# Kernel optimization log

Hardware: AMD Instinct MI355X
Metric: run time of the kernel (lower is better)

## Reference

```python
import jax
import jax.numpy as jnp
from jax import lax
import numpy as np

D_MODEL = 1024
BATCH = 16
SEQ = 256
DEPTH = 4
DEC_BATCH = 4
DEC_SEQ = 1024

GRID_W = 64
N_EVEN = (DEPTH + 1) // 2
N_ODD = DEPTH // 2
N_MOD = 6
D_FF = 4 * D_MODEL
EPS = 1e-6

SSD_HEADS = 16
SSD_HEADDIM = 64
D_SSD = SSD_HEADS * SSD_HEADDIM
SSD_GROUPS = 4
D_STATE = 128
SSD_CONV_CH = D_SSD + 2 * SSD_GROUPS * D_STATE
IN_SSD = D_SSD + SSD_CONV_CH + 2 * SSD_HEADS
SSD_CHUNK = 64

RWKV_HEADS = 16
RWKV_HEAD = 64
D_RWKV = RWKV_HEADS * RWKV_HEAD
DECAY_LORA = 64
AAA_LORA = 64
GATE_LORA = 128
IN_RWKV = 3 * D_RWKV + 2 * DECAY_LORA + 2 * AAA_LORA + GATE_LORA
RWKV_LN_EPS = 64e-5

GLA_HEADS = 4
GLA_DK = 128
GLA_DV = 256
GLA_GATE_RANK = 16
GLA_TAU = 16.0
GLA_CHUNK = 16
IN_GLA = 2 * GLA_HEADS * GLA_DK + 2 * GLA_HEADS * GLA_DV + 2 * GLA_GATE_RANK

ML_HEADS = 4
ML_DK = 128
ML_DV = 256
ML_CHUNK = 64
IN_ML = 2 * ML_HEADS * ML_DK + 2 * ML_HEADS * ML_DV + 4 * ML_HEADS

IN_AB = IN_SSD + IN_RWKV
IN_CD = IN_GLA + IN_ML
D_MIX_AB = D_SSD + D_RWKV
D_MIX_CD = GLA_HEADS * GLA_DV + ML_HEADS * ML_DV


def rmsnorm(x, g):
    xf = x.astype(jnp.float32)
    y = xf * lax.rsqrt(jnp.mean(xf * xf, axis=-1, keepdims=True) + EPS)
    return y.astype(x.dtype) * g


def head_rmsnorm(x, g, n_heads):
    shp = x.shape
    y = rmsnorm(x.reshape(shp[:-1] + (n_heads, shp[-1] // n_heads)), g.reshape(n_heads, -1))
    return y.reshape(shp)


def head_layernorm(x, w, b, n_heads):
    shp = x.shape
    xf = x.reshape(shp[:-1] + (n_heads, shp[-1] // n_heads)).astype(jnp.float32)
    mu = jnp.mean(xf, axis=-1, keepdims=True)
    var = jnp.mean(jnp.square(xf - mu), axis=-1, keepdims=True)
    y = ((xf - mu) * lax.rsqrt(var + RWKV_LN_EPS)).reshape(shp).astype(x.dtype)
    return y * w + b


def short_conv(x, w, b, grid_rows):
    bsz, t, ch = x.shape
    w = w.astype(x.dtype)
    if grid_rows is None:
        y = lax.conv_general_dilated(x, w[1][:, None, :], (1,), 'SAME',
                                     dimension_numbers=('NWC', 'WIO', 'NWC'), feature_group_count=ch)
    else:
        y = lax.conv_general_dilated(x.reshape(bsz, grid_rows, GRID_W, ch), w[:, :, None, :], (1, 1), 'SAME',
                                     dimension_numbers=('NHWC', 'HWIO', 'NHWC'), feature_group_count=ch)
        y = y.reshape(bsz, t, ch)
    return y + b


def token_shift(x):
    xp = jnp.pad(x, ((0, 0), (1, 1), (0, 0)))
    return 0.5 * (xp[:, :-2] + xp[:, 2:])


def chunked_linear_scan(q, k, v, log_a, s0, chunk):
    out_dtype = v.dtype
    f32 = jnp.float32
    bsz, nh, t, _ = q.shape
    dv = v.shape[-1]
    nc = t // chunk
    q, k, v, la = (u.astype(f32).reshape(bsz, nh, nc, chunk, -1) for u in (q, k, v, log_a))
    b = jnp.cumsum(la, axis=3)
    b_last = b[:, :, :, -1:]
    causal = jnp.tril(jnp.ones((chunk, chunk), dtype=bool))
    if la.shape[-1] == 1:
        b0 = b[..., 0]
        seg = b0[..., :, None] - b0[..., None, :]
        dec = jnp.where(causal, jnp.exp(jnp.where(causal, seg, 0.0)), 0.0)
        scores = jnp.einsum('bhntk,bhnsk->bhnts', q, k) * dec
    else:
        cm = causal[:, :, None]
        seg = b[:, :, :, :, None, :] - b[:, :, :, None, :, :]
        dec = jnp.where(cm, jnp.exp(jnp.where(cm, seg, 0.0)), 0.0)
        scores = jnp.einsum('bhntk,bhnsk,bhntsk->bhnts', q, k, dec)
    o_intra = jnp.einsum('bhnts,bhnsv->bhntv', scores, v)
    ds = jnp.einsum('bhnsk,bhnsv->bhnkv', k * jnp.exp(b_last - b), v)
    g = jnp.exp(b_last[:, :, :, 0])

    def step(s, inp):
        g_c, ds_c = inp
        return g_c[..., None] * s + ds_c, s

    s_fin, s_start = lax.scan(step, s0.astype(f32), (jnp.moveaxis(g, 2, 0), jnp.moveaxis(ds, 2, 0)))
    s_start = jnp.moveaxis(s_start, 0, 2)
    o_inter = jnp.einsum('bhntk,bhnkv->bhntv', q * jnp.exp(b), s_start)
    o = (o_intra + o_inter).reshape(bsz, nh, t, dv)
    return o.astype(out_dtype), s_fin.astype(out_dtype)


def chunked_mlstm(q, k, v, i_pre, log_f, c0, n0, m0, chunk):
    out_dtype = v.dtype
    f32 = jnp.float32
    bsz, nh, t, _ = q.shape
    dv = v.shape[-1]
    nc = t // chunk
    q, k, v = (u.astype(f32).reshape(bsz, nh, nc, chunk, -1) for u in (q, k, v))
    ig, lf = (u.astype(f32).reshape(bsz, nh, nc, chunk) for u in (i_pre, log_f))
    b = jnp.cumsum(lf, axis=-1)
    causal = jnp.tril(jnp.ones((chunk, chunk), dtype=bool))
    dmat = jnp.where(causal, b[..., :, None] - b[..., None, :] + ig[..., None, :], -jnp.inf)
    lw_tail = b[..., -1:] - b + ig
    m_loc = jnp.max(lw_tail, axis=-1)
    w_tail = jnp.exp(lw_tail - m_loc[..., None])
    dc = jnp.einsum('bhns,bhnsk,bhnsv->bhnkv', w_tail, k, v)
    dn = jnp.einsum('bhns,bhnsk->bhnk', w_tail, k)
    g = b[..., -1]

    def step(carry, inp):
        c_s, n_s, m_s = carry
        g_c, ml_c, dc_c, dn_c = inp
        m_new = jnp.maximum(g_c + m_s, ml_c)
        a_old = jnp.exp(g_c + m_s - m_new)
        a_new = jnp.exp(ml_c - m_new)
        c_n = a_old[..., None, None] * c_s + a_new[..., None, None] * dc_c
        n_n = a_old[..., None] * n_s + a_new[..., None] * dn_c
        return (c_n, n_n, m_new), (c_s, n_s, m_s)

    xs = tuple(jnp.moveaxis(u, 2, 0) for u in (g, m_loc, dc, dn))
    (c_f, n_f, m_f), (c_st, n_st, m_st) = lax.scan(step, (c0.astype(f32), n0.astype(f32), m0.astype(f32)), xs)
    c_st, n_st, m_st = (jnp.moveaxis(u, 0, 2) for u in (c_st, n_st, m_st))
    m_inter = b + m_st[..., None]
    m_t = jnp.maximum(m_inter, jnp.max(dmat, axis=-1))
    w_inter = jnp.exp(m_inter - m_t)
    s_qk = jnp.einsum('bhntk,bhnsk->bhnts', q, k) * jnp.exp(dmat - m_t[..., None])
    num = jnp.einsum('bhnts,bhnsv->bhntv', s_qk, v) + w_inter[..., None] * jnp.einsum('bhntk,bhnkv->bhntv', q, c_st)
    den = jnp.sum(s_qk, axis=-1) + w_inter * jnp.einsum('bhntk,bhnk->bhnt', q, n_st)
    h = num / jnp.maximum(jnp.abs(den), jnp.exp(-m_t))[..., None]
    return h.reshape(bsz, nh, t, dv).astype(out_dtype), (c_f.astype(out_dtype), n_f.astype(out_dtype), m_f.astype(out_dtype))


def rwkv7_scan(r, log_w, k, v, kk, a, s0):
    out_dtype = v.dtype
    xs = tuple(jnp.moveaxis(u.astype(jnp.float32), 1, 0) for u in (r, log_w, k, v, kk, a))

    def step(s, inp):
        r_t, lw_t, k_t, v_t, kk_t, a_t = inp
        s_kk = jnp.einsum('bhvk,bhk->bhv', s, kk_t)
        s = (s * jnp.exp(lw_t)[:, :, None, :] - s_kk[..., None] * (kk_t * a_t)[:, :, None, :]
             + v_t[..., None] * k_t[:, :, None, :])
        return s, jnp.einsum('bhvk,bhk->bhv', s, r_t)

    s_fin, ys = lax.scan(step, s0.astype(jnp.float32), xs)
    return jnp.moveaxis(ys, 0, 1).astype(out_dtype), s_fin.astype(out_dtype)


def mixer_ab(h, s_ssd, s_rwkv, grid_rows, p):
    bsz, t, _ = h.shape
    proj = h @ p['w_in']
    ssd_in, rw_in = proj[..., :IN_SSD], proj[..., IN_SSD:]

    z = ssd_in[..., :D_SSD]
    xbc = jax.nn.silu(short_conv(ssd_in[..., D_SSD:D_SSD + SSD_CONV_CH], p['ssd_conv_w'], p['ssd_conv_b'], grid_rows))
    dt_raw = ssd_in[..., D_SSD + SSD_CONV_CH:].reshape(bsz, t, 2, SSD_HEADS)
    xs = xbc[..., :D_SSD].reshape(bsz, t, SSD_HEADS, SSD_HEADDIM)
    bc = xbc[..., D_SSD:].reshape(bsz, t, 2, SSD_GROUPS, D_STATE)
    rep = SSD_HEADS // SSD_GROUPS
    b_h = jnp.repeat(bc[:, :, 0], rep, axis=2)
    c_h = jnp.repeat(bc[:, :, 1], rep, axis=2)
    dt = jax.nn.softplus(dt_raw.astype(jnp.float32) + p['ssd_dt_bias'])
    log_a = dt * -jnp.exp(p['ssd_a_log'].astype(jnp.float32))
    q = c_h.transpose(0, 2, 1, 3)
    v = xs.transpose(0, 2, 1, 3)
    ys, ss = [], []
    for d in range(2):
        k = (b_h * dt[:, :, d, :, None]).transpose(0, 2, 1, 3)
        la = log_a[:, :, d].transpose(0, 2, 1)[..., None]
        args = (q, k, v, la) if d == 0 else tuple(jnp.flip(u, 2) for u in (q, k, v, la))
        y, s = chunked_linear_scan(*args, s_ssd[:, d], SSD_CHUNK)
        ys.append(y if d == 0 else jnp.flip(y, 2))
        ss.append(s)
    y_ssd = (ys[0] + ys[1]).transpose(0, 2, 1, 3) + xs * p['ssd_d'][:, None]
    y_ssd = rmsnorm(y_ssd.reshape(bsz, t, D_SSD) * jax.nn.silu(z), p['ssd_norm'])

    rw = rw_in + p['rwkv_mu'] * (token_shift(rw_in) - rw_in)
    o4 = 3 * D_RWKV + 2 * DECAY_LORA
    o5 = o4 + 2 * AAA_LORA
    r, k, v, wd, ad, gd = jnp.split(rw, [D_RWKV, 2 * D_RWKV, 3 * D_RWKV, o4, o5], axis=-1)
    wd = wd.reshape(bsz, t, 2, DECAY_LORA)
    ad = ad.reshape(bsz, t, 2, AAA_LORA)
    w_pre = (p['rwkv_w0'] + jnp.einsum('btdr,drc->btdc', jnp.tanh(wd), p['rwkv_w2'])).astype(jnp.float32)
# ... rest of the reference not shown
```

## Files before the change

kernel.hip:

```cpp
#include <hip/hip_runtime.h>
#include <hip/hip_cooperative_groups.h>
#include <cstdio>
#include <cstdint>
namespace cg = cooperative_groups;

#define LAS __attribute__((address_space(3)))
typedef unsigned short bf16_t;
typedef short bf16x8 __attribute__((ext_vector_type(8)));
typedef float f32x4 __attribute__((ext_vector_type(4)));
typedef float f32x2 __attribute__((ext_vector_type(2)));
typedef unsigned u32x4 __attribute__((ext_vector_type(4)));
typedef unsigned u32x2 __attribute__((ext_vector_type(2)));

constexpr int MTOK = 8192, DM = 1024, DFF = 4096;
constexpr int N_AB = 6560, N_AB_P = 6656, N_CD = 6192, N_CD_P = 6400;
constexpr int PROJ_LD_AB = N_AB_P, PROJ_LD_CD = N_CD_P;
constexpr int PREP_LD = 7168, LOUT_LD = 5120, LORA_K = 384, YLD = 2048;
constexpr int IN_SSD = 3104, IN_GLA = 3104;
constexpr size_t MiB = 1u << 20;
constexpr size_t WS_MOD = 0, WS_CTL = 512 * 1024, CTL_BYTES = 16384, WS_DT = 1 * MiB, WS_DA = 3 * MiB, WS_WIN = 5 * MiB, WS_WOUT = 19 * MiB, WS_WUP = 23 * MiB, WS_WDN = 31 * MiB,
                 WS_WLORA = 39 * MiB, WS_H = 41 * MiB, WS_PROJ = 57 * MiB, WS_PREP = 161 * MiB, WS_MIX = 273 * MiB, WS_MP = 305 * MiB,
                 WS_LORAA = 369 * MiB, WS_END = 375 * MiB;
constexpr size_t O_X = 0, O_SSD = 8388608, O_RWKV = 16777216, O_GLA = 20971520, O_MC = 29360128, O_MN = 37748736, O_MM = 37781504;

// ... 416 lines not shown
                const f32x4 k0 = *(const f32x4*)(kkw + c - 1024), k1 = *(const f32x4*)(kkw + c - 1024 + 4);
                const float kv[8] = {k0.x, k0.y, k0.z, k0.w, k1.x, k1.y, k1.z, k1.w}; float ss = 0.f;
#pragma unroll
                for (int e = 0; e < 8; ++e) { x[e] *= kv[e]; ss += x[e] * x[e]; }
                ss += __shfl_xor(ss, 1); ss += __shfl_xor(ss, 2); ss += __shfl_xor(ss, 4);
                const float rn = rsqrtf(ss + 1e-12f);
#pragma unroll
                for (int e = 0; e < 8; ++e) x[e] *= rn;
                *(u32x4*)(orow + 6144 + (c - 1024)) = pack8(x); }
            else if (it < 6) { *(u32x4*)(orow + 5120 + (c - 2048)) = pack8(x); }
            else { const int cc = c - 3072;
#pragma unroll
                for (int e = 0; e < 8; ++e) x[e] = cc < 128 ? tanhf_(x[e]) : (cc < 256 ? x[e] : sigmoidf_(x[e]));
                *(u32x4*)(LA + (size_t)m * LORA_K + cc) = pack8(x); }
        }
    }
}
__device__ __forceinline__ void phase_prep_odd(const Params& P, const Ctx& C, int j) {
    const bf16_t* PROJ = (const bf16_t*)(P.ws + WS_PROJ); bf16_t* PREP = (bf16_t*)(P.ws + WS_PREP);
    const float* cw = P.in[I_MCONVW] + (size_t)j * 9 * 1024; const float* cb = P.in[I_MCONVB] + j * 1024;
    const int gw = C.bid * 8 + C.wave, NGW = C.G * 8, lane = C.lane;
    for (int m = gw; m < MTOK; m += NGW) {
        const bool samp = m >= 4096; const int t = samp ? ((m - 4096) & 1023) : (m & 255); const int base = m - t;
#pragma unroll 1
        for (int it = 0; it < 2; ++it) { const int ch = it * 512 + lane * 8; float acc[8];
            conv8(PROJ, PROJ_LD_CD, IN_GLA, base, t, samp, cw, cb, 1024, ch, acc);
#pragma unroll
            for (int e = 0; e < 8; ++e) acc[e] = siluf_(acc[e]);
            *(u32x4*)(PREP + (size_t)m * PREP_LD + ch) = pack8(acc); }
    }
}

constexpr int CS_QLD = 136, CS_SLD = 72;
constexpr int CS_QS = 0, CS_KS = 17408, CS_KT = 34816, CS_VT = 53248, CS_PS = 64768, CS_ST = 73984, CS_LA = 95744, CS_TOT = 128512, CS_BV = 131072, CS_IG = 131328, CS_GW = 131584, CS_MS = 140288, CS_FV = 140352, CS_DTV = 140608;
__device__ __forceinline__ bf16x8 lds_frag(const LAS bf16_t* p) { return *(const LAS bf16x8*)p; }
template <int MODE>
__device__ __forceinline__ void chunk_scan(const Params& P, const Ctx& C, int j, int s, int dir, int h, int vs) {
    const int tid = C.tid, lane = C.lane, w = C.wave, fr = lane & 15, fq = lane >> 4;
    const int T = s < 16 ? 256 : 1024, base = s < 16 ? s * 256 : 4096 + (s - 16) * 1024, nch = T >> 6;
    const bf16_t* PROJ = (const bf16_t*)(P.ws + WS_PROJ); const bf16_t* PREP = (const bf16_t*)(P.ws + WS_PREP);
    bf16_t* Y = (bf16_t*)(P.ws + WS_MP) + (size_t)dir * MTOK * YLD;
    LAS bf16_t* Qs = (LAS bf16_t*)(C.lds + CS_QS); LAS bf16_t* Ks = (LAS bf16_t*)(C.lds + CS_KS); LAS bf16_t* Kt = (LAS bf16_t*)(C.lds + CS_KT); LAS bf16_t* Vt = (LAS bf16_t*)(C.lds + CS_VT);
    LAS bf16_t* Ps = (LAS bf16_t*)(C.lds + CS_PS); LAS bf16_t* St = (LAS bf16_t*)(C.lds + CS_ST);
    LAS float* LA = (LAS float*)(C.lds + CS_LA); LAS float* TOT = (LAS float*)(C.lds + CS_TOT); LAS float* BV = (LAS float*)(C.lds + CS_BV); LAS float* IG = (LAS float*)(C.lds + CS_IG);
    LAS float* GW = (LAS float*)(C.lds + CS_GW); LAS float* MS = (LAS float*)(C.lds + CS_MS); LAS float* FV = (LAS float*)(C.lds + CS_FV); LAS float* DTV = (LAS float*)(C.lds + CS_DTV);
    constexpr int NVT = MODE == 2 ? 5 : 4;
    const int si = tid >> 3, kq = tid & 7;
    __syncthreads();
    if (MODE == 1) {
        const float* gwp = P.in[I_GGW] + (size_t)(j * 2 + dir) * 16 * 512 + h * 128;
        for (int i = tid; i < 16 * 128; i += 512) GW[i] = gwp[(i >> 7) * 512 + (i & 127)];
        if (tid < 128) GW[2048 + tid] = P.in[I_GGB][(j * 2 + dir) * 512 + h * 128 + tid];
    }
    f32x4 Sacc[NVT];
    {
        const float* s0 = nullptr; int kstride = 64; float em0 = 1.f;
        if (s >= 16) { const int b = s - 16;
            if (MODE == 0) { s0 = P.in[I_SSSD] + ((size_t)((b * 2 + j) * 2 + dir) * 16 + h) * 8192; kstride = 64; }
            if (MODE == 1) { s0 = P.in[I_SGLA] + ((size_t)((b * 2 + j) * 2 + dir) * 4 + h) * 32768 + vs * 64; kstride = 256; }
            if (MODE == 2) { s0 = P.in[I_SMC] + ((size_t)((b * 2 + j) * 2 + dir) * 4 + h) * 32768 + vs * 64; kstride = 256; em0 = __expf(P.in[I_SMM][((b * 2 + j) * 2 + dir) * 4 + h]); } }
#pragma unroll
        for (int vt = 0; vt < 4; ++vt)
#pragma unroll
            for (int e = 0; e < 4; ++e) Sacc[vt][e] = s0 ? s0[(size_t)(16 * w + 4 * fq + e) * kstride + 16 * vt + fr] * em0 : 0.f;
        if (MODE == 2) {
            const float* n0 = s >= 16 ? P.in[I_SMN] + ((size_t)(((s - 16) * 2 + j) * 2 + dir) * 4 + h) * 128 : nullptr;
#pragma unroll
            for (int e = 0; e < 4; ++e) Sacc[NVT - 1][e] = (n0 && fr == 0) ? n0[16 * w + 4 * fq + e] * em0 : 0.f;
            if (tid == 0) MS[0] = s >= 16 ? P.in[I_SMM][(((s - 16) * 2 + j) * 2 + dir) * 4 + h] : 0.f;
            for (int i = tid; i < 16 * CS_SLD; i += 512) Vt[64 * CS_SLD + i] = (bf16_t)((i < CS_SLD) ? 0x3F80 : 0);
        }
#pragma unroll
        for (int vt = 0; vt < NVT; ++vt) { u32x2 wv; wv.x = pk2(Sacc[vt][0], Sacc[vt][1]); wv.y = pk2(Sacc[vt][2], Sacc[vt][3]); *(LAS u32x2*)(St + (16 * vt + fr) * CS_QLD + 16 * w + 4 * fq) = wv; }
    }
    u32x4 rq0, rq1, rk0, rk1, rg0, rg1; float rla = 0.f, rig = 0.f, rdt = 0.f;
    unsigned short rkt[16], rvt[8];
    const int kx = tid & 127, tgk = tid >> 7, vx = tid & 63, tgv = tid >> 6;
    auto tok = [&](int c, int i) { const int st0 = c * 64 + i; return base + (dir ? (T - 1 - st0) : st0); };
    auto load_raw = [&](int c) {
        const int m = tok(c, si); const int m1 = tok(c, tid & 63);
        const bf16_t* krow; const bf16_t* vrow; int kld, vld;
        if (MODE == 0) { const int g = h >> 2; const bf16_t* pr = PREP + (size_t)m * PREP_LD;
            rq0 = *(const u32x4*)(pr + 1536 + g * 128 + 16 * kq); rq1 = *(const u32x4*)(pr + 1536 + g * 128 + 16 * kq + 8);
            rk0 = *(const u32x4*)(pr + 1024 + g * 128 + 16 * kq); rk1 = *(const u32x4*)(pr + 1024 + g * 128 + 16 * kq + 8);
            if (tid < 64) { rla = ((const float*)(P.ws + WS_DA))[(size_t)m1 * 32 + dir * 16 + h]; rdt = ((const float*)(P.ws + WS_DT))[(size_t)m1 * 32 + dir * 16 + h]; }
            krow = PREP + 1024 + g * 128 + kx; kld = PREP_LD; vrow = PREP + h * 64 + vx; vld = PREP_LD; }
        if (MODE == 1) { const bf16_t* pr = PROJ + (size_t)m * PROJ_LD_CD;
            rq0 = *(const u32x4*)(pr + h * 128 + 16 * kq); rq1 = *(const u32x4*)(pr + h * 128 + 16 * kq + 8);
            rk0 = *(const u32x4*)(pr + 512 + h * 128 + 16 * kq); rk1 = *(const u32x4*)(pr + 512 + h * 128 + 16 * kq + 8);
            rg0 = *(const u32x4*)(pr + 3072 + dir * 16); rg1 = *(const u32x4*)(pr + 3072 + dir * 16 + 8);
            krow = PROJ + 512 + h * 128 + kx; kld = PROJ_LD_CD; vrow = PROJ + 1024 + h * 256 + vs * 64 + vx; vld = PROJ_LD_CD; }
        if (MODE == 2) { const bf16_t* pp = PREP + (size_t)m * PREP_LD;
            rq0 = *(const u32x4*)(pp + h * 128 + 16 * kq); rq1 = *(const u32x4*)(pp + h * 128 + 16 * kq + 8);
            rk0 = *(const u32x4*)(pp + 512 + h * 128 + 16 * kq); rk1 = *(const u32x4*)(pp + 512 + h * 128 + 16 * kq + 8);
            if (tid < 64) { const bf16_t* p1 = PROJ + (size_t)m1 * PROJ_LD_CD + IN_GLA + 3072; rig = bf2f(p1[dir * 4 + h]); rla = bf2f(p1[8 + dir * 4 + h]); }
            krow = PREP + 512 + h * 128 + kx; kld = PREP_LD; vrow = PROJ + IN_GLA + 1024 + h * 256 + vs * 64 + vx; vld = PROJ_LD_CD; }
        { const bf16_t* kp = krow + (size_t)tok(c, 16 * tgk) * kld; const long ks_ = dir ? -(long)kld : (long)kld;
#pragma unroll
          for (int jj = 0; jj < 16; ++jj) { rkt[jj] = *kp; kp += ks_; }
          const bf16_t* vp = vrow + (size_t)tok(c, 8 * tgv) * vld; const long vs_ = dir ? -(long)vld : (long)vld;
#pragma unroll
          for (int jj = 0; jj < 8; ++jj) { rvt[jj] = *vp; vp += vs_; } }
    };
    load_raw(0);
    __syncthreads();
    const int ycol0 = (MODE == 0 ? h * 64 : (MODE == 1 ? h * 256 + vs * 64 : 1024 + h * 256 + vs * 64));
    for (int c = 0; c < nch; ++c) {
        if (MODE == 1) {
            float gd[16]; unpack8(rg0, gd); unpack8(rg1, gd + 8);
#pragma unroll
            for (int q4 = 0; q4 < 4; ++q4) { f32x4 gp = *(LAS f32x4*)(GW + 2048 + 16 * kq + 4 * q4);
#pragma unroll
                for (int r = 0; r < 16; ++r) gp = gp + *(LAS f32x4*)(GW + r * 128 + 16 * kq + 4 * q4) * gd[r];
                f32x4 la;
#pragma unroll
                for (int e = 0; e < 4; ++e) la[e] = logsigmoidf_(gp[e]) * 0.0625f;
                *(LAS f32x4*)(LA + si * 128 + 16 * kq + 4 * q4) = la; }
        } else if (tid < 64) {
            float ig = 0.f, la = rla;
            if (MODE == 2) { ig = rig + P.in[I_MIB][(j * 2 + dir) * 4 + h]; la = logsigmoidf_(rla + P.in[I_MFB][(j * 2 + dir) * 4 + h]); }
            float x = la;
            x += __int_as_float(__builtin_amdgcn_update_dpp(0, __float_as_int(x), 0x111, 0xF, 0xF, true));
            x += __int_as_float(__builtin_amdgcn_update_dpp(0, __float_as_int(x), 0x112, 0xF, 0xF, true));
            x += __int_as_float(__builtin_amdgcn_update_dpp(0, __float_as_int(x), 0x114, 0xF, 0xF, true));
            x += __int_as_float(__builtin_amdgcn_update_dpp(0, __float_as_int(x), 0x118, 0xF, 0xF, true));
            { const float t0 = __int_as_float(__builtin_amdgcn_readlane(__float_as_int(x), 15)), t1 = __int_as_float(__builtin_amdgcn_readlane(__float_as_int(x), 31)), t2 = __int_as_float(__builtin_amdgcn_readlane(__float_as_int(x), 47));
              const int rw = lane >> 4; x += (rw > 0 ? t0 : 0.f) + (rw > 1 ? t1 : 0.f) + (rw > 2 ? t2 : 0.f); }
            const float bl = __int_as_float(__builtin_amdgcn_readlane(__float_as_int(x), 63));
            const float kgn = MODE == 2 ? 0.08838834764831845f * __expf(ig) : 1.f;
            BV[tid] = x; IG[tid] = kgn; FV[tid] = kgn * __expf(bl - x); DTV[tid] = MODE == 0 ? rdt : 1.f;
            if (MODE == 2) { float ml = bl - x + ig;
                ml = fmaxf(ml, __int_as_float(__builtin_amdgcn_update_dpp(__float_as_int(ml), __float_as_int(ml), 0xB1, 0xF, 0xF, false)));
                ml = fmaxf(ml, __int_as_float(__builtin_amdgcn_update_dpp(__float_as_int(ml), __float_as_int(ml), 0x4E, 0xF, 0xF, false)));
                ml = fmaxf(ml, __int_as_float(__builtin_amdgcn_update_dpp(__float_as_int(ml), __float_as_int(ml), 0x141, 0xF, 0xF, false)));
                ml = fmaxf(ml, __int_as_float(__builtin_amdgcn_update_dpp(__float_as_int(ml), __float_as_int(ml), 0x140, 0xF, 0xF, false)));
                const float m01 = fmaxf(__int_as_float(__builtin_amdgcn_readlane(__float_as_int(ml), 0)), __int_as_float(__builtin_amdgcn_readlane(__float_as_int(ml), 16)));
                const float m23 = fmaxf(__int_as_float(__builtin_amdgcn_readlane(__float_as_int(ml), 32)), __int_as_float(__builtin_amdgcn_readlane(__float_as_int(ml), 48)));
                if (tid == 0) MS[0] = fmaxf(bl + MS[0], fmaxf(m01, m23)); }
        }
        __syncthreads();
        if (MODE == 1) {
            const int k = tid & 127, qd = tid >> 7; float run = 0.f;
#pragma unroll
            for (int jj = 0; jj < 16; ++jj) { run += LA[(16 * qd + jj) * 128 + k]; LA[(16 * qd + jj) * 128 + k] = run; }
            TOT[qd * 128 + k] = run;
            __syncthreads();
            if (tid < 128) TOT[4 * 128 + tid] = __expf(TOT[tid] + TOT[128 + tid] + TOT[256 + tid] + TOT[384 + tid]);
        }
        {
            float q[16], k[16]; unpack8(rq0, q); unpack8(rq1, q + 8); unpack8(rk0, k); unpack8(rk1, k + 8);
            float qs[16], ks[16];
            if (MODE == 1) { const int qd = si >> 4;
#pragma unroll
                for (int e4 = 0; e4 < 4; ++e4) { const int kk = 16 * kq + 4 * e4; const f32x4 bb = *(LAS f32x4*)(LA + si * 128 + kk), t0 = *(LAS f32x4*)(TOT + kk), t1 = *(LAS f32x4*)(TOT + 128 + kk), t2 = *(LAS f32x4*)(TOT + 256 + kk);
#pragma unroll
                    for (int e = 0; e < 4; ++e) { const float b = bb[e] + (qd > 0 ? t0[e] : 0.f) + (qd > 1 ? t1[e] : 0.f) + (qd > 2 ? t2[e] : 0.f);
                        qs[4 * e4 + e] = q[4 * e4 + e] * 0.08838834764831845f * __expf(b); ks[4 * e4 + e] = k[4 * e4 + e] * __expf(fminf(-b, 80.f)); } }
            } else { const float kgn = IG[si];
#pragma unroll
                for (int e = 0; e < 16; ++e) { qs[e] = q[e]; ks[e] = k[e] * kgn; } }
            *(LAS u32x4*)(Qs + si * CS_QLD + 16 * kq) = pack8(qs); *(LAS u32x4*)(Qs + si * CS_QLD + 16 * kq + 8) = pack8(qs + 8);
            *(LAS u32x4*)(Ks + si * CS_QLD + 16 * kq) = pack8(ks); *(LAS u32x4*)(Ks + si * CS_QLD + 16 * kq + 8) = pack8(ks + 8);
        }
        __syncthreads();
        {
            float kt[16];
            if (MODE == 1) { float off = 0.f; const float t0 = TOT[kx], t1 = TOT[128 + kx], t2 = TOT[256 + kx], t3 = TOT[384 + kx];
                off = (tgk > 0 ? t0 : 0.f) + (tgk > 1 ? t1 : 0.f) + (tgk > 2 ? t2 : 0.f); const float bl = (t0 + t1) + (t2 + t3);
#pragma unroll
                for (int jj = 0; jj < 16; ++jj) kt[jj] = bf2f(rkt[jj]) * __expf(bl - (LA[(16 * tgk + jj) * 128 + kx] + off));
            } else {
#pragma unroll
                for (int jj = 0; jj < 16; ++jj) kt[jj] = bf2f(rkt[jj]) * FV[16 * tgk + jj]; }
            *(LAS u32x4*)(Kt + kx * CS_SLD + 16 * tgk) = pack8(kt); *(LAS u32x4*)(Kt + kx * CS_SLD + 16 * tgk + 8) = pack8(kt + 8);
            float vt8[8];
#pragma unroll
            for (int jj = 0; jj < 8; ++jj) vt8[jj] = bf2f(rvt[jj]) * (MODE == 0 ? DTV[8 * tgv + jj] : 1.f);
            *(LAS u32x4*)(Vt + vx * CS_SLD + 8 * tgv) = pack8(vt8);
        }
        if (c + 1 < nch) load_raw(c + 1);
        const int tt = w >> 1;
#pragma unroll
        for (int sj = 0; sj < 2; ++sj) { const int st = 2 * (w & 1) + sj; u32x2 wv; wv.x = 0u; wv.y = 0u;
            if (st <= tt) { f32x4 acc = (f32x4){0.f, 0.f, 0.f, 0.f};
#pragma unroll
                for (int kk = 0; kk < 4; ++kk) acc = __builtin_amdgcn_mfma_f32_16x16x32_bf16(lds_frag(Ks + (16 * st + fr) * CS_QLD + 32 * kk + 8 * fq), lds_frag(Qs + (16 * tt + fr) * CS_QLD + 32 * kk + 8 * fq), acc, 0, 0, 0);
                const int tg = 16 * tt + fr, sg = 16 * st + 4 * fq;
                if (MODE != 1) { const float bt = BV[tg]; const f32x4 bs = *(LAS f32x4*)(BV + sg);
#pragma unroll
                    for (int e = 0; e < 4; ++e) acc[e] *= __expf(fminf(bt - bs[e], 0.f)); }
#pragma unroll
                for (int e = 0; e < 4; ++e) acc[e] = (sg + e <= tg) ? acc[e] : 0.f;
                wv.x = pk2(acc[0], acc[1]); wv.y = pk2(acc[2], acc[3]); }
            *(LAS u32x2*)(Ps + (16 * tt + fr) * CS_SLD + 16 * st + 4 * fq) = wv; }
        __syncthreads();
        {
            const int tg = 16 * tt + fr; const int stp = c * 64 + tg; const int m = base + (dir ? (T - 1 - stp) : stp);
            const float ebt = MODE == 1 ? 1.f : __expf(BV[tg]);
            bf16x8 pf[2], qf[4];
#pragma unroll
            for (int ks2 = 0; ks2 < 2; ++ks2) pf[ks2] = lds_frag(Ps + tg * CS_SLD + 32 * ks2 + 8 * fq);
#pragma unroll
            for (int kk = 0; kk < 4; ++kk) qf[kk] = lds_frag(Qs + tg * CS_QLD + 32 * kk + 8 * fq);
            float rden = 1.f;
            if (MODE == 2) { f32x4 ai = (f32x4){0.f, 0.f, 0.f, 0.f}, ao = (f32x4){0.f, 0.f, 0.f, 0.f};
#pragma unroll
                for (int ks2 = 0; ks2 < 2; ++ks2) ai = __builtin_amdgcn_mfma_f32_16x16x32_bf16(lds_frag(Vt + (64 + fr) * CS_SLD + 32 * ks2 + 8 * fq), pf[ks2], ai, 0, 0, 0);
#pragma unroll
                for (int kk = 0; kk < 4; ++kk) ao = __builtin_amdgcn_mfma_f32_16x16x32_bf16(lds_frag(St + (64 + fr) * CS_QLD + 32 * kk + 8 * fq), qf[kk], ao, 0, 0, 0);
                const float den = __shfl(ai[0] + ao[0] * ebt, fr); rden = 1.f / fmaxf(fabsf(den), 1.f); }
#pragma unroll
            for (int vj = 0; vj < 2; ++vj) { const int vt = 2 * (w & 1) + vj; f32x4 ai = (f32x4){0.f, 0.f, 0.f, 0.f}, ao = (f32x4){0.f, 0.f, 0.f, 0.f};
#pragma unroll
                for (int ks2 = 0; ks2 < 2; ++ks2) ai = __builtin_amdgcn_mfma_f32_16x16x32_bf16(lds_frag(Vt + (16 * vt + fr) * CS_SLD + 32 * ks2 + 8 * fq), pf[ks2], ai, 0, 0, 0);
#pragma unroll
                for (int kk = 0; kk < 4; ++kk) ao = __builtin_amdgcn_mfma_f32_16x16x32_bf16(lds_frag(St + (16 * vt + fr) * CS_QLD + 32 * kk + 8 * fq), qf[kk], ao, 0, 0, 0);
                u32x2 wv; wv.x = pk2((ai[0] + ao[0] * ebt) * rden, (ai[1] + ao[1] * ebt) * rden); wv.y = pk2((ai[2] + ao[2] * ebt) * rden, (ai[3] + ao[3] * ebt) * rden);
                *(u32x2*)(Y + (size_t)m * YLD + ycol0 + 16 * vt + 4 * fq) = wv; }
        }
        {
            f32x4 dec; if (MODE == 1) dec = *(LAS f32x4*)(TOT + 4 * 128 + 16 * w + 4 * fq); else { const float d = __expf(BV[63]); dec = (f32x4){d, d, d, d}; }
            bf16x8 kf[2];
#pragma unroll
            for (int ks2 = 0; ks2 < 2; ++ks2) kf[ks2] = lds_frag(Kt + (16 * w + fr) * CS_SLD + 32 * ks2 + 8 * fq);
#pragma unroll
            for (int vt = 0; vt < NVT; ++vt) { Sacc[vt] = Sacc[vt] * dec;
#pragma unroll
                for (int ks2 = 0; ks2 < 2; ++ks2) Sacc[vt] = __builtin_amdgcn_mfma_f32_16x16x32_bf16(kf[ks2], lds_frag(Vt + (16 * vt + fr) * CS_SLD + 32 * ks2 + 8 * fq), Sacc[vt], 0, 0, 0); }
        }
        __syncthreads();
#pragma unroll
        for (int vt = 0; vt < NVT; ++vt) { u32x2 wv; wv.x = pk2(Sacc[vt][0], Sacc[vt][1]); wv.y = pk2(Sacc[vt][2], Sacc[vt][3]); *(LAS u32x2*)(St + (16 * vt + fr) * CS_QLD + 16 * w + 4 * fq) = wv; }
    }
    if (s < 16) {
        float* o; int kstride; float sc = 1.f;
        if (MODE == 0) { o = P.out + O_SSD + ((size_t)((s * 2 + j) * 2 + dir) * 16 + h) * 8192; kstride = 64; }
        else { o = P.out + (MODE == 1 ? O_GLA : O_MC) + ((size_t)((s * 2 + j) * 2 + dir) * 4 + h) * 32768 + vs * 64; kstride = 256; }
        if (MODE == 2) { __syncthreads(); sc = __expf(-MS[0]); }
#pragma unroll
        for (int vt = 0; vt < 4; ++vt)
#pragma unroll
            for (int e = 0; e < 4; ++e) o[(size_t)(16 * w + 4 * fq + e) * kstride + 16 * vt + fr] = Sacc[vt][e] * sc;
        if (MODE == 2 && vs == 0) {
            if (fr == 0) {
#pragma unroll
                for (int e = 0; e < 4; ++e) P.out[O_MN + ((size_t)((s * 2 + j) * 2 + dir) * 4 + h) * 128 + 16 * w + 4 * fq + e] = Sacc[NVT - 1][e] * sc; }
            if (tid == 0) P.out[O_MM + ((s * 2 + j) * 2 + dir) * 4 + h] = MS[0]; }
    }
}

struct RwOps { f32x4 kk0, kk1, w0, w1, kd0, kd1, ka0, ka1, r0, r1; f32x2 vv; };
__device__ __forceinline__ RwOps rw_ops(const LAS float* B, int tt, int kg, int vg) {
    const LAS float* p = B + tt * 64 + 4 * kg; RwOps o;
    o.kk0 = *(const LAS f32x4*)(p + 4096); o.kk1 = *(const LAS f32x4*)(p + 4096 + 32); o.w0 = *(const LAS f32x4*)(p + 1024); o.w1 = *(const LAS f32x4*)(p + 1024 + 32);
    o.kd0 = *(const LAS f32x4*)(p + 2048); o.kd1 = *(const LAS f32x4*)(p + 2048 + 32); o.ka0 = *(const LAS f32x4*)(p + 5120); o.ka1 = *(const LAS f32x4*)(p + 5120 + 32);
    o.r0 = *(const LAS f32x4*)(p); o.r1 = *(const LAS f32x4*)(p + 32); o.vv = *(const LAS f32x2*)(B + 3072 + tt * 64 + 2 * vg); return o;
}
__device__ __forceinline__ void rwkv_pair(const Params& P, const Ctx& C, int j, int bq, bool lng) {
    const int niter = lng ? 64 : 32; const bool act = !lng || C.tid < 256;
    const int tid = C.tid, half = tid >> 8, tl = tid & 255, kg = tl & 7, vg = tl >> 3;
    const bf16_t* PREP = (const bf16_t*)(P.ws + WS_PREP); const bf16_t* LOUT = (const bf16_t*)(P.ws + WS_PROJ);
    constexpr int BUFSZ = 6 * 1024;
    LAS float* L0 = (LAS float*)C.lds + half * 2 * BUFSZ;
    const int stt = tl >> 4, sc4 = (tl & 15) * 4;
    auto unit_of = [&](int cc, int& s, int& dir, int& h, int& lc) {
        if (lng) { s = 16 + (bq >> 5); dir = (bq >> 4) & 1; h = bq & 15; lc = cc; }
        else { const int q = 4 * bq + 2 * half + (cc >> 4); s = q >> 5; dir = (q >> 4) & 1; h = q & 15; lc = cc & 15; } };
    f32x2 S2[8];
    auto init_state = [&](int s, int dir, int h) {
        const float* s0 = s >= 16 ? P.in[I_SRWKV] + (((size_t)(((s - 16) * 2 + j) * 2 + dir) * 16 + h) * 64 + 2 * vg) * 64 : nullptr;
#pragma unroll
        for (int hh = 0; hh < 2; ++hh) { const f32x4 u0 = s0 ? *(const f32x4*)(s0 + 32 * hh + 4 * kg) : (f32x4){0.f, 0.f, 0.f, 0.f}, u1 = s0 ? *(const f32x4*)(s0 + 64 + 32 * hh + 4 * kg) : (f32x4){0.f, 0.f, 0.f, 0.f};
#pragma unroll
// ... 34 lines not shown
        for (int tt = 0; tt < 16; ++tt) {
            const RwOps nx = rw_ops(B, (tt + 1) & 15, kg, vg);
            const int step = lc * 16 + tt; const int m = base + (dir ? (T - 1 - step) : step);
            f32x2 da = (f32x2){0.f, 0.f}, db = (f32x2){0.f, 0.f};
#pragma unroll
            for (int e = 0; e < 4; ++e) { da = da + S2[e] * (f32x2){cur.kk0[e], cur.kk0[e]}; db = db + S2[4 + e] * (f32x2){cur.kk1[e], cur.kk1[e]}; }
            const f32x2 d2 = da + db;
            f32x2 sk2; sk2.x = row_sum8(d2.x); sk2.y = row_sum8(d2.y);
            f32x2 ya = (f32x2){0.f, 0.f}, yb = (f32x2){0.f, 0.f};
#pragma unroll
            for (int e = 0; e < 4; ++e) {
                S2[e] = S2[e] * (f32x2){cur.w0[e], cur.w0[e]} - sk2 * (f32x2){cur.ka0[e], cur.ka0[e]} + cur.vv * (f32x2){cur.kd0[e], cur.kd0[e]};
                S2[4 + e] = S2[4 + e] * (f32x2){cur.w1[e], cur.w1[e]} - sk2 * (f32x2){cur.ka1[e], cur.ka1[e]} + cur.vv * (f32x2){cur.kd1[e], cur.kd1[e]};
                ya = ya + S2[e] * (f32x2){cur.r0[e], cur.r0[e]}; yb = yb + S2[4 + e] * (f32x2){cur.r1[e], cur.r1[e]}; }
            const f32x2 y2 = ya + yb;
            const float y0 = row_sum8(y2.x), y1 = row_sum8(y2.y);
            if (kg == 0) *(unsigned*)(Y + (size_t)m * YLD) = pg8::cvt_pk_bf16(y0, y1);
            cur = nx;
        }
        const int nchU = lng ? 64 : 16;
        if (lc == nchU - 1 && s < 16) { float* o = P.out + O_RWKV + (((size_t)((s * 2 + j) * 2 + dir) * 16 + h) * 64 + 2 * vg) * 64;
#pragma unroll
            for (int hh = 0; hh < 2; ++hh) { *(f32x4*)(o + 32 * hh + 4 * kg) = (f32x4){S2[hh * 4].x, S2[hh * 4 + 1].x, S2[hh * 4 + 2].x, S2[hh * 4 + 3].x};
                *(f32x4*)(o + 64 + 32 * hh + 4 * kg) = (f32x4){S2[hh * 4].y, S2[hh * 4 + 1].y, S2[hh * 4 + 2].y, S2[hh * 4 + 3].y}; } }
        if (cc + 1 < niter) { write_lds(L0 + ((cc + 1) & 1) * BUFSZ);
            if (lc == nchU - 1) { int s2, d2_, h2, lc2; unit_of(cc + 1, s2, d2_, h2, lc2); init_state(s2, d2_, h2); } }
        }
        __syncthreads();
    }
}

__device__ __forceinline__ void scan_unit(const Params& P, const Ctx& C, int l, int type, int q) {
    const int j = l >> 1; const bool ev = (l & 1) == 0;
    int s, idx;
    if (q < 128) { s = 16 + (q >> 5); idx = q & 31; } else { const int r = q - 128; s = r >> 5; idx = r & 31; }
    if (ev) { const int dir = idx >> 4, h = idx & 15; chunk_scan<0>(P, C, j, s, dir, h, 0); }
    else { const int dir = idx >> 4, h = (idx >> 2) & 3, vs = idx & 3; if (type == 0) chunk_scan<1>(P, C, j, s, dir, h, vs); else chunk_scan<2>(P, C, j, s, dir, h, vs); }
}
__device__ __forceinline__ void phase_scan(const Params& P, const Ctx& C0, int l) {
    const int G = C0.G, bid = C0.bid; const bool ev = (l & 1) == 0;
    if (ev) {
        if (G == 256) {
            rwkv_pair(P, fresh_ctx(C0.lds), l >> 1, bid < 128 ? bid : bid - 128, bid < 128);
#pragma unroll 1
            for (int it = 0; it < 4; ++it) { if (bid < 128 && it > 0) break; const int q = bid < 128 ? bid : 128 + (bid - 128) * 4 + it; scan_unit(P, fresh_ctx(C0.lds), l, 0, q); }
        } else {
#pragma unroll 1
            for (int x = bid; x < 256 + 640; x += G) { if (x < 256) rwkv_pair(P, fresh_ctx(C0.lds), l >> 1, x < 128 ? x : x - 128, x < 128); else scan_unit(P, fresh_ctx(C0.lds), l, 0, x - 256); }
        }
        return;
    }
#pragma unroll 1
    for (int it = 0; it < 1280; ++it) {
        int type, q;
        if (G == 256) { if (bid < 128) { if (it >= 2) break; type = 1 - it; q = bid; } else { if (it >= 8) break; type = 1 - (it >> 2); q = 128 + (bid - 128) * 4 + (it & 3); } }
        else { const int x = bid + it * G; if (x >= 1280) break; type = 1 - x / 640; q = x % 640; }
        scan_unit(P, fresh_ctx(C0.lds), l, type, q);
    }
}

__device__ __forceinline__ void ld16(const bf16_t* p, float* o) { unpack8(*(const u32x4*)p, o); unpack8(*(const u32x4*)(p + 8), o + 8); }
__device__ __forceinline__ void ld16f(const float* p, float* o) {
#pragma unroll
    for (int q = 0; q < 4; ++q) { const f32x4 v = *(const f32x4*)(p + 4 * q); o[4 * q] = v.x; o[4 * q + 1] = v.y; o[4 * q + 2] = v.z; o[4 * q + 3] = v.w; } }
__device__ __forceinline__ void st16(bf16_t* p, const float* o) { *(u32x4*)p = pack8(o); *(u32x4*)(p + 8) = pack8(o + 8); }
__device__ __forceinline__ void phase_post(const Params& P, const Ctx& C, int l) {
    const int j = l >> 1; const bool ev = (l & 1) == 0;
    const bf16_t* PROJ = (const bf16_t*)(P.ws + WS_PROJ); const bf16_t* PREP = (const bf16_t*)(P.ws + WS_PREP);
    const bf16_t* Y0 = (const bf16_t*)(P.ws + WS_MP); const bf16_t* Y1 = Y0 + (size_t)MTOK * YLD; bf16_t* MIX = (bf16_t*)(P.ws + WS_MIX);
    const int gw = C.bid * 8 + C.wave, NGW = C.G * 8, lane = C.lane, c0 = lane * 16;
    for (int m = gw; m < MTOK; m += NGW) {
        float ya[16], yb[16], t0[16], t1[16], o[16];
        if (ev) {
            const bf16_t* pp = PREP + (size_t)m * PREP_LD;
            ld16(Y0 + (size_t)m * YLD + c0, ya); ld16(Y1 + (size_t)m * YLD + c0, yb); ld16(pp + c0, t0); ld16(pp + 2048 + c0, t1);
            const float dsk = P.in[I_SSDD][j * 16 + (lane >> 2)]; float ss = 0.f;
#pragma unroll
            for (int e = 0; e < 16; ++e) { o[e] = (ya[e] + yb[e] + t0[e] * dsk) * t1[e]; ss += o[e] * o[e]; }
            const float rs = rsqrtf(wave_sum(ss) * (1.f / 1024.f) + 1e-6f);
            ld16f(P.in[I_SSDN] + j * 1024 + c0, t0);
#pragma unroll
            for (int e = 0; e < 16; ++e) o[e] = o[e] * rs * t0[e];
            st16(MIX + (size_t)m * 2048 + c0, o);
            ld16(Y0 + (size_t)m * YLD + 1024 + c0, ya); ld16(Y1 + (size_t)m * YLD + 1024 + c0, yb);
            float mu = 0.f;
#pragma unroll
            for (int e = 0; e < 16; ++e) { ya[e] += yb[e]; mu += ya[e]; }
            mu += __shfl_xor(mu, 1); mu += __shfl_xor(mu, 2); mu *= (1.f / 64.f);
            float var = 0.f;
// ... 109 lines not shown
```

Measured before the change: 3.455 ms.

## Widen GLA scan units to 128 value columns and compute gates with MFMA

GLA chunk-scan units now cover 128 value columns instead of 64, which halves the number of GLA units so the key/decay work is shared across more values. The per-token gate projection moves from an LDS-staged fp32 loop to two bf16 MFMAs that use a hi/lo split of the weights to keep precision. For GLA the K/V transpose write is moved before the barrier to save one sync. The LDS map becomes mode-dependent and the odd-layer scan work distribution across blocks is rebalanced. In exchange, register pressure rises and the per-block load becomes less even.

```diff
diff --git a/kernel.hip b/kernel.hip
--- a/kernel.hip
+++ b/kernel.hip
@@ -472,7 +472,7 @@
 }
 
 constexpr int CS_QLD = 136, CS_SLD = 72;
-constexpr int CS_QS = 0, CS_KS = 17408, CS_KT = 34816, CS_VT = 53248, CS_PS = 64768, CS_ST = 73984, CS_LA = 95744, CS_TOT = 128512, CS_BV = 131072, CS_IG = 131328, CS_GW = 131584, CS_MS = 140288, CS_FV = 140352, CS_DTV = 140608;
+constexpr int CS_QS = 0, CS_KS = 17408, CS_KT = 34816, CS_VT = 53248;
 __device__ __forceinline__ bf16x8 lds_frag(const LAS bf16_t* p) { return *(const LAS bf16x8*)p; }
 template <int MODE>
 __device__ __forceinline__ void chunk_scan(const Params& P, const Ctx& C, int j, int s, int dir, int h, int vs) {
@@ -481,26 +481,33 @@
     const bf16_t* PROJ = (const bf16_t*)(P.ws + WS_PROJ); const bf16_t* PREP = (const bf16_t*)(P.ws + WS_PREP);
     bf16_t* Y = (bf16_t*)(P.ws + WS_MP) + (size_t)dir * MTOK * YLD;
     LAS bf16_t* Qs = (LAS bf16_t*)(C.lds + CS_QS); LAS bf16_t* Ks = (LAS bf16_t*)(C.lds + CS_KS); LAS bf16_t* Kt = (LAS bf16_t*)(C.lds + CS_KT); LAS bf16_t* Vt = (LAS bf16_t*)(C.lds + CS_VT);
+    constexpr int NV = MODE == 1 ? 128 : 64, NVC = NV / 16, VROWS = NV + (MODE == 2 ? 16 : 0);
+    constexpr int CS_ST = CS_VT + VROWS * CS_SLD * 2, CS_LA = CS_ST + VROWS * CS_QLD * 2, CS_PS = CS_LA  , CS_TOT = CS_LA + 32768,
+                  CS_BV = CS_TOT + 2560, CS_IG = CS_BV + 256, CS_FV = CS_IG + 256, CS_DTV = CS_FV + 256, CS_MS = CS_DTV + 256;
+    static_assert(CS_MS + 64 <= LDS_BYTES - 16, "chunk-scan LDS map");
     LAS bf16_t* Ps = (LAS bf16_t*)(C.lds + CS_PS); LAS bf16_t* St = (LAS bf16_t*)(C.lds + CS_ST);
     LAS float* LA = (LAS float*)(C.lds + CS_LA); LAS float* TOT = (LAS float*)(C.lds + CS_TOT); LAS float* BV = (LAS float*)(C.lds + CS_BV); LAS float* IG = (LAS float*)(C.lds + CS_IG);
-    LAS float* GW = (LAS float*)(C.lds + CS_GW); LAS float* MS = (LAS float*)(C.lds + CS_MS); LAS float* FV = (LAS float*)(C.lds + CS_FV); LAS float* DTV = (LAS float*)(C.lds + CS_DTV);
-    constexpr int NVT = MODE == 2 ? 5 : 4;
+    LAS float* MS = (LAS float*)(C.lds + CS_MS); LAS float* FV = (LAS float*)(C.lds + CS_FV); LAS float* DTV = (LAS float*)(C.lds + CS_DTV);
+    constexpr int NVT = NVC + (MODE == 2 ? 1 : 0);
     const int si = tid >> 3, kq = tid & 7;
     __syncthreads();
+    bf16x8 gwa_hi = {0, 0, 0, 0, 0, 0, 0, 0}, gwa_lo = {0, 0, 0, 0, 0, 0, 0, 0}; f32x4 gb4 = {0.f, 0.f, 0.f, 0.f};
     if (MODE == 1) {
-        const float* gwp = P.in[I_GGW] + (size_t)(j * 2 + dir) * 16 * 512 + h * 128;
-        for (int i = tid; i < 16 * 128; i += 512) GW[i] = gwp[(i >> 7) * 512 + (i & 127)];
-        if (tid < 128) GW[2048 + tid] = P.in[I_GGB][(j * 2 + dir) * 512 + h * 128 + tid];
+        const float* gwp = P.in[I_GGW] + (size_t)(j * 2 + dir) * 16 * 512 + h * 128 + 16 * w + fr;
+        if (fq < 2) {
+#pragma unroll
+            for (int e = 0; e < 8; ++e) { const float g = gwp[(8 * fq + e) * 512]; const unsigned hb = f2bf(g); const float rem = g - bf2f(hb); gwa_hi[e] = (short)hb; gwa_lo[e] = (short)f2bf(rem); } }
+        gb4 = *(const f32x4*)(P.in[I_GGB] + (j * 2 + dir) * 512 + h * 128 + 16 * w + 4 * fq);
     }
     f32x4 Sacc[NVT];
     {
         const float* s0 = nullptr; int kstride = 64; float em0 = 1.f;
         if (s >= 16) { const int b = s - 16;
             if (MODE == 0) { s0 = P.in[I_SSSD] + ((size_t)((b * 2 + j) * 2 + dir) * 16 + h) * 8192; kstride = 64; }
-            if (MODE == 1) { s0 = P.in[I_SGLA] + ((size_t)((b * 2 + j) * 2 + dir) * 4 + h) * 32768 + vs * 64; kstride = 256; }
+            if (MODE == 1) { s0 = P.in[I_SGLA] + ((size_t)((b * 2 + j) * 2 + dir) * 4 + h) * 32768 + vs * NV; kstride = 256; }
             if (MODE == 2) { s0 = P.in[I_SMC] + ((size_t)((b * 2 + j) * 2 + dir) * 4 + h) * 32768 + vs * 64; kstride = 256; em0 = __expf(P.in[I_SMM][((b * 2 + j) * 2 + dir) * 4 + h]); } }
 #pragma unroll
-        for (int vt = 0; vt < 4; ++vt)
+        for (int vt = 0; vt < NVC; ++vt)
 #pragma unroll
             for (int e = 0; e < 4; ++e) Sacc[vt][e] = s0 ? s0[(size_t)(16 * w + 4 * fq + e) * kstride + 16 * vt + fr] * em0 : 0.f;
         if (MODE == 2) {
@@ -513,9 +520,10 @@
 #pragma unroll
         for (int vt = 0; vt < NVT; ++vt) { u32x2 wv; wv.x = pk2(Sacc[vt][0], Sacc[vt][1]); wv.y = pk2(Sacc[vt][2], Sacc[vt][3]); *(LAS u32x2*)(St + (16 * vt + fr) * CS_QLD + 16 * w + 4 * fq) = wv; }
     }
-    u32x4 rq0, rq1, rk0, rk1, rg0, rg1; float rla = 0.f, rig = 0.f, rdt = 0.f;
-    unsigned short rkt[16], rvt[8];
-    const int kx = tid & 127, tgk = tid >> 7, vx = tid & 63, tgv = tid >> 6;
+    u32x4 rq0, rq1, rk0, rk1, rgd[4]; float rla = 0.f, rig = 0.f, rdt = 0.f;
+    constexpr int NVTOK = MODE == 1 ? 16 : 8;
+    unsigned short rkt[16], rvt[NVTOK];
+    const int kx = tid & 127, tgk = tid >> 7, vx = tid & (NV - 1), tgv = MODE == 1 ? (tid >> 7) : (tid >> 6);
     auto tok = [&](int c, int i) { const int st0 = c * 64 + i; return base + (dir ? (T - 1 - st0) : st0); };
     auto load_raw = [&](int c) {
         const int m = tok(c, si); const int m1 = tok(c, tid & 63);
@@ -528,8 +536,9 @@
         if (MODE == 1) { const bf16_t* pr = PROJ + (size_t)m * PROJ_LD_CD;
             rq0 = *(const u32x4*)(pr + h * 128 + 16 * kq); rq1 = *(const u32x4*)(pr + h * 128 + 16 * kq + 8);
             rk0 = *(const u32x4*)(pr + 512 + h * 128 + 16 * kq); rk1 = *(const u32x4*)(pr + 512 + h * 128 + 16 * kq + 8);
-            rg0 = *(const u32x4*)(pr + 3072 + dir * 16); rg1 = *(const u32x4*)(pr + 3072 + dir * 16 + 8);
-            krow = PROJ + 512 + h * 128 + kx; kld = PROJ_LD_CD; vrow = PROJ + 1024 + h * 256 + vs * 64 + vx; vld = PROJ_LD_CD; }
+#pragma unroll
+            for (int t4 = 0; t4 < 4; ++t4) { rgd[t4] = (u32x4){0u, 0u, 0u, 0u}; if (fq < 2) rgd[t4] = *(const u32x4*)(PROJ + (size_t)tok(c, 16 * t4 + fr) * PROJ_LD_CD + 3072 + dir * 16 + 8 * fq); }
+            krow = PROJ + 512 + h * 128 + kx; kld = PROJ_LD_CD; vrow = PROJ + 1024 + h * 256 + vs * NV + vx; vld = PROJ_LD_CD; }
         if (MODE == 2) { const bf16_t* pp = PREP + (size_t)m * PREP_LD;
             rq0 = *(const u32x4*)(pp + h * 128 + 16 * kq); rq1 = *(const u32x4*)(pp + h * 128 + 16 * kq + 8);
             rk0 = *(const u32x4*)(pp + 512 + h * 128 + 16 * kq); rk1 = *(const u32x4*)(pp + 512 + h * 128 + 16 * kq + 8);
@@ -538,24 +547,22 @@
         { const bf16_t* kp = krow + (size_t)tok(c, 16 * tgk) * kld; const long ks_ = dir ? -(long)kld : (long)kld;
 #pragma unroll
           for (int jj = 0; jj < 16; ++jj) { rkt[jj] = *kp; kp += ks_; }
-          const bf16_t* vp = vrow + (size_t)tok(c, 8 * tgv) * vld; const long vs_ = dir ? -(long)vld : (long)vld;
-#pragma unroll
-          for (int jj = 0; jj < 8; ++jj) { rvt[jj] = *vp; vp += vs_; } }
+          const bf16_t* vp = vrow + (size_t)tok(c, NVTOK * tgv) * vld; const long vs_ = dir ? -(long)vld : (long)vld;
+#pragma unroll
+          for (int jj = 0; jj < NVTOK; ++jj) { rvt[jj] = *vp; vp += vs_; } }
     };
     load_raw(0);
     __syncthreads();
-    const int ycol0 = (MODE == 0 ? h * 64 : (MODE == 1 ? h * 256 + vs * 64 : 1024 + h * 256 + vs * 64));
+    const int ycol0 = (MODE == 0 ? h * 64 : (MODE == 1 ? h * 256 + vs * NV : 1024 + h * 256 + vs * 64));
     for (int c = 0; c < nch; ++c) {
         if (MODE == 1) {
-            float gd[16]; unpack8(rg0, gd); unpack8(rg1, gd + 8);
-#pragma unroll
-            for (int q4 = 0; q4 < 4; ++q4) { f32x4 gp = *(LAS f32x4*)(GW + 2048 + 16 * kq + 4 * q4);
-#pragma unroll
-                for (int r = 0; r < 16; ++r) gp = gp + *(LAS f32x4*)(GW + r * 128 + 16 * kq + 4 * q4) * gd[r];
+#pragma unroll
+            for (int t4 = 0; t4 < 4; ++t4) { f32x4 acc = (f32x4){0.f, 0.f, 0.f, 0.f}; const bf16x8 gf = __builtin_bit_cast(bf16x8, rgd[t4]);
+                acc = __builtin_amdgcn_mfma_f32_16x16x32_bf16(gwa_hi, gf, acc, 0, 0, 0); acc = __builtin_amdgcn_mfma_f32_16x16x32_bf16(gwa_lo, gf, acc, 0, 0, 0);
                 f32x4 la;
 #pragma unroll
-                for (int e = 0; e < 4; ++e) la[e] = logsigmoidf_(gp[e]) * 0.0625f;
-                *(LAS f32x4*)(LA + si * 128 + 16 * kq + 4 * q4) = la; }
+                for (int e = 0; e < 4; ++e) la[e] = logsigmoidf_(acc[e] + gb4[e]) * 0.0625f;
+                *(LAS f32x4*)(LA + (16 * t4 + fr) * 128 + 16 * w + 4 * fq) = la; }
         } else if (tid < 64) {
             float ig = 0.f, la = rla;
             if (MODE == 2) { ig = rig + P.in[I_MIB][(j * 2 + dir) * 4 + h]; la = logsigmoidf_(rla + P.in[I_MFB][(j * 2 + dir) * 4 + h]); }
@@ -602,7 +609,7 @@
             *(LAS u32x4*)(Qs + si * CS_QLD + 16 * kq) = pack8(qs); *(LAS u32x4*)(Qs + si * CS_QLD + 16 * kq + 8) = pack8(qs + 8);
             *(LAS u32x4*)(Ks + si * CS_QLD + 16 * kq) = pack8(ks); *(LAS u32x4*)(Ks + si * CS_QLD + 16 * kq + 8) = pack8(ks + 8);
         }
-        __syncthreads();
+        if (MODE == 1)
         {
             float kt[16];
             if (MODE == 1) { float off = 0.f; const float t0 = TOT[kx], t1 = TOT[128 + kx], t2 = TOT[256 + kx], t3 = TOT[384 + kx];
@@ -613,10 +620,29 @@
 #pragma unroll
                 for (int jj = 0; jj < 16; ++jj) kt[jj] = bf2f(rkt[jj]) * FV[16 * tgk + jj]; }
             *(LAS u32x4*)(Kt + kx * CS_SLD + 16 * tgk) = pack8(kt); *(LAS u32x4*)(Kt + kx * CS_SLD + 16 * tgk + 8) = pack8(kt + 8);
-            float vt8[8];
-#pragma unroll
-            for (int jj = 0; jj < 8; ++jj) vt8[jj] = bf2f(rvt[jj]) * (MODE == 0 ? DTV[8 * tgv + jj] : 1.f);
-            *(LAS u32x4*)(Vt + vx * CS_SLD + 8 * tgv) = pack8(vt8);
+            float vt8[NVTOK];
+#pragma unroll
+            for (int jj = 0; jj < NVTOK; ++jj) vt8[jj] = bf2f(rvt[jj]) * (MODE == 0 ? DTV[NVTOK * tgv + jj] : 1.f);
+            *(LAS u32x4*)(Vt + vx * CS_SLD + NVTOK * tgv) = pack8(vt8);
+            if (NVTOK == 16) *(LAS u32x4*)(Vt + vx * CS_SLD + NVTOK * tgv + 8) = pack8(vt8 + 8);
+        }
+        __syncthreads();
+        if (MODE != 1)
+        {
+            float kt[16];
+            if (MODE == 1) { float off = 0.f; const float t0 = TOT[kx], t1 = TOT[128 + kx], t2 = TOT[256 + kx], t3 = TOT[384 + kx];
+                off = (tgk > 0 ? t0 : 0.f) + (tgk > 1 ? t1 : 0.f) + (tgk > 2 ? t2 : 0.f); const float bl = (t0 + t1) + (t2 + t3);
+#pragma unroll
+                for (int jj = 0; jj < 16; ++jj) kt[jj] = bf2f(rkt[jj]) * __expf(bl - (LA[(16 * tgk + jj) * 128 + kx] + off));
+            } else {
+#pragma unroll
+                for (int jj = 0; jj < 16; ++jj) kt[jj] = bf2f(rkt[jj]) * FV[16 * tgk + jj]; }
+            *(LAS u32x4*)(Kt + kx * CS_SLD + 16 * tgk) = pack8(kt); *(LAS u32x4*)(Kt + kx * CS_SLD + 16 * tgk + 8) = pack8(kt + 8);
+            float vt8[NVTOK];
+#pragma unroll
+            for (int jj = 0; jj < NVTOK; ++jj) vt8[jj] = bf2f(rvt[jj]) * (MODE == 0 ? DTV[NVTOK * tgv + jj] : 1.f);
+            *(LAS u32x4*)(Vt + vx * CS_SLD + NVTOK * tgv) = pack8(vt8);
+            if (NVTOK == 16) *(LAS u32x4*)(Vt + vx * CS_SLD + NVTOK * tgv + 8) = pack8(vt8 + 8);
         }
         if (c + 1 < nch) load_raw(c + 1);
         const int tt = w >> 1;
@@ -650,7 +676,7 @@
                 for (int kk = 0; kk < 4; ++kk) ao = __builtin_amdgcn_mfma_f32_16x16x32_bf16(lds_frag(St + (64 + fr) * CS_QLD + 32 * kk + 8 * fq), qf[kk], ao, 0, 0, 0);
                 const float den = __shfl(ai[0] + ao[0] * ebt, fr); rden = 1.f / fmaxf(fabsf(den), 1.f); }
 #pragma unroll
-            for (int vj = 0; vj < 2; ++vj) { const int vt = 2 * (w & 1) + vj; f32x4 ai = (f32x4){0.f, 0.f, 0.f, 0.f}, ao = (f32x4){0.f, 0.f, 0.f, 0.f};
+            for (int vj = 0; vj < NVC / 2; ++vj) { const int vt = (NVC / 2) * (w & 1) + vj; f32x4 ai = (f32x4){0.f, 0.f, 0.f, 0.f}, ao = (f32x4){0.f, 0.f, 0.f, 0.f};
 #pragma unroll
                 for (int ks2 = 0; ks2 < 2; ++ks2) ai = __builtin_amdgcn_mfma_f32_16x16x32_bf16(lds_frag(Vt + (16 * vt + fr) * CS_SLD + 32 * ks2 + 8 * fq), pf[ks2], ai, 0, 0, 0);
 #pragma unroll
@@ -675,10 +701,10 @@
     if (s < 16) {
         float* o; int kstride; float sc = 1.f;
         if (MODE == 0) { o = P.out + O_SSD + ((size_t)((s * 2 + j) * 2 + dir) * 16 + h) * 8192; kstride = 64; }
-        else { o = P.out + (MODE == 1 ? O_GLA : O_MC) + ((size_t)((s * 2 + j) * 2 + dir) * 4 + h) * 32768 + vs * 64; kstride = 256; }
+        else { o = P.out + (MODE == 1 ? O_GLA : O_MC) + ((size_t)((s * 2 + j) * 2 + dir) * 4 + h) * 32768 + vs * NV; kstride = 256; }
         if (MODE == 2) { __syncthreads(); sc = __expf(-MS[0]); }
 #pragma unroll
-        for (int vt = 0; vt < 4; ++vt)
+        for (int vt = 0; vt < NVC; ++vt)
 #pragma unroll
             for (int e = 0; e < 4; ++e) o[(size_t)(16 * w + 4 * fq + e) * kstride + 16 * vt + fr] = Sacc[vt][e] * sc;
         if (MODE == 2 && vs == 0) {
@@ -779,10 +805,10 @@
 
 __device__ __forceinline__ void scan_unit(const Params& P, const Ctx& C, int l, int type, int q) {
     const int j = l >> 1; const bool ev = (l & 1) == 0;
-    int s, idx;
-    if (q < 128) { s = 16 + (q >> 5); idx = q & 31; } else { const int r = q - 128; s = r >> 5; idx = r & 31; }
-    if (ev) { const int dir = idx >> 4, h = idx & 15; chunk_scan<0>(P, C, j, s, dir, h, 0); }
-    else { const int dir = idx >> 4, h = (idx >> 2) & 3, vs = idx & 3; if (type == 0) chunk_scan<1>(P, C, j, s, dir, h, vs); else chunk_scan<2>(P, C, j, s, dir, h, vs); }
+    if (ev || type == 1) { int s, idx; if (q < 128) { s = 16 + (q >> 5); idx = q & 31; } else { const int r = q - 128; s = r >> 5; idx = r & 31; }
+        if (ev) chunk_scan<0>(P, C, j, s, idx >> 4, idx & 15, 0); else chunk_scan<2>(P, C, j, s, idx >> 4, (idx >> 2) & 3, idx & 3); }
+    else { int s, idx; if (q < 64) { s = 16 + (q >> 4); idx = q & 15; } else { const int r = q - 64; s = r >> 4; idx = r & 15; }
+        chunk_scan<1>(P, C, j, s, idx >> 3, (idx >> 1) & 3, idx & 1); }
 }
 __device__ __forceinline__ void phase_scan(const Params& P, const Ctx& C0, int l) {
     const int G = C0.G, bid = C0.bid; const bool ev = (l & 1) == 0;
@@ -798,10 +824,13 @@
         return;
     }
 #pragma unroll 1
-    for (int it = 0; it < 1280; ++it) {
+    for (int it = 0; it < 960; ++it) {
         int type, q;
-        if (G == 256) { if (bid < 128) { if (it >= 2) break; type = 1 - it; q = bid; } else { if (it >= 8) break; type = 1 - (it >> 2); q = 128 + (bid - 128) * 4 + (it & 3); } }
-        else { const int x = bid + it * G; if (x >= 1280) break; type = 1 - x / 640; q = x % 640; }
+        if (G == 256) {
+            if (bid < 64) { if (it >= 2) break; type = it; q = it == 0 ? bid : 128 + bid; }
+            else if (bid < 192) { if (it >= 3) break; type = it == 0 ? 1 : 0; q = it == 0 ? bid - 64 : 64 + 2 * (bid - 64) + (it - 1); }
+            else { if (it >= 7) break; type = 1; q = 128 + 64 + 7 * (bid - 192) + it; }
+        } else { const int x = bid + it * G; if (x >= 960) break; type = x < 320 ? 0 : 1; q = x < 320 ? x : x - 320; }
         scan_unit(P, fresh_ctx(C0.lds), l, type, q);
     }
 }
```

Result: faster. 3.308 ms (-4.2%).
